# Kernel tuning notes

Measured on AMD Instinct MI355X. Metric: run time of the kernel, lower is better.

## Reference

```python
import math
import jax, jax.numpy as jnp
from jax import lax

D_MODEL = 1024
BATCH = 2
SEQ = 8192
DEPTH = 1
DEC_BATCH = 32
DEC_SEQ = 8
PAST_LEN = 8192
PAGE_SIZE = 128

N_HEADS = 8
N_KV = 2
HEAD_DIM = 64
HPG = N_HEADS // N_KV
CMP_LEN = 32
CMP_STRIDE = 16
SEL_BLOCK = 64
N_SEL = 16
WINDOW = 512
Q_BLOCK = 128
SSM_WIDTH = 512
SSM_GROUP = 16
N_SSM_GROUPS = SSM_WIDTH // SSM_GROUP
SSM_STATE = 64
N_KEYS = 128
N_EXPERTS = N_KEYS * N_KEYS
PEER_HEADS = 8
PEER_DK = 128
PEER_TOPK = 16
PEER_BLOCK = 128

NSA_WIDTH = N_HEADS * HEAD_DIM
KV_WIDTH = N_KV * HEAD_DIM
MIX_WIDTH = NSA_WIDTH + SSM_WIDTH
GATE_WIDTH = 3 * N_HEADS
IN_SIZES = [NSA_WIDTH] + [KV_WIDTH] * 6 + [GATE_WIDTH, SSM_WIDTH, SSM_WIDTH]
IN_COLS = sum(IN_SIZES)
IN_SPLITS = [sum(IN_SIZES[:i + 1]) for i in range(len(IN_SIZES) - 1)]
EPS = 1e-6
NEG = -1e30
FORCE = 1e4


def rmsnorm(x, g):
    xf = x.astype(jnp.float32)
    y = xf * lax.rsqrt(jnp.mean(xf * xf, axis=-1, keepdims=True) + EPS) * g.astype(jnp.float32)
    return y.astype(x.dtype)


def project(x, norm_g, w_in):
    B, T = x.shape[:2]
    h = rmsnorm(x, norm_g) @ w_in
    q, kc, vc, ks, vs, kw, vw, gt, u, z = jnp.split(h, IN_SPLITS, axis=-1)
    q = q.reshape(B, T, N_KV, HPG, HEAD_DIM)
    kv = [t.reshape(B, T, N_KV, HEAD_DIM) for t in (kc, vc, ks, vs, kw, vw)]
    return q, kv, gt, u, z


def compress(kv, w1, w2, pe):
    B, L = kv.shape[:2]
    n_cmp = (L - CMP_LEN) // CMP_STRIDE + 1
    R = CMP_LEN // CMP_STRIDE
    n_chunk = n_cmp + R - 1
    chunks = kv[:, :n_chunk * CMP_STRIDE].reshape(B, n_chunk, CMP_STRIDE, N_KV, HEAD_DIM)
    w1r = w1.reshape(R, CMP_STRIDE, HEAD_DIM, HEAD_DIM)
    per = pe.reshape(R, CMP_STRIDE, HEAD_DIM)
    hid = sum(jnp.einsum('bnsgd,sde->bnge', chunks[:, r:r + n_cmp] + per[r][:, None, :], w1r[r],
                         preferred_element_type=jnp.float32) for r in range(R))
    return jnp.einsum('bnge,ef->bngf', jax.nn.gelu(hid), w2.astype(jnp.float32))


def to_blocks(k):
    B, L = k.shape[:2]
    n_blk = -(-L // SEL_BLOCK)
    k = jnp.pad(k, ((0, 0), (0, n_blk * SEL_BLOCK - L), (0, 0), (0, 0)))
    return k.reshape(B, n_blk, SEL_BLOCK, N_KV, HEAD_DIM).transpose(0, 3, 1, 2, 4)


def nsa_attend(q, gates, t_pos, k_cmp, v_cmp, k_blk, v_blk, k_win, v_win, win_pos):
    f32 = jnp.float32
    B, Tq = q.shape[:2]
    scale = HEAD_DIM ** -0.5
    n_cmp = k_cmp.shape[1]
    cmp_start = jnp.arange(n_cmp, dtype=jnp.int32) * CMP_STRIDE
    cmp_ok = (cmp_start + CMP_LEN - 1)[None, :] <= t_pos[:, None]
    s = jnp.einsum('btghd,bngd->btghn', q, k_cmp, preferred_element_type=f32) * scale
    s = jnp.where(cmp_ok[None, :, None, None, :], s, NEG)
    p_cmp = jax.nn.softmax(s, axis=-1) * jnp.any(cmp_ok, axis=-1)[None, :, None, None, None]
    o_cmp = jnp.einsum('btghn,bngd->btghd', p_cmp, v_cmp.astype(f32))
    n_blk = k_blk.shape[2]
    blk_start = jnp.arange(n_blk, dtype=jnp.int32) * SEL_BLOCK
    cover = ((cmp_start[:, None] < blk_start[None, :] + SEL_BLOCK)
             & (cmp_start[:, None] + CMP_LEN > blk_start[None, :])).astype(f32)
    imp = jnp.einsum('btghn,ns->btgs', p_cmp, cover)
    cur = t_pos // SEL_BLOCK
    bid = jnp.arange(n_blk, dtype=jnp.int32)
    forced = (bid[None, :] == 0) | (bid[None, :] == cur[:, None]) | (bid[None, :] == cur[:, None] - 1)
    imp = jnp.where(forced[None, :, None, :], FORCE, imp)
    imp = jnp.where((blk_start[None, :] <= t_pos[:, None])[None, :, None, :], imp, NEG)
    n_top = min(N_SEL, n_blk)
    _, top = lax.top_k(imp, n_top)
    bi = jnp.arange(B)[:, None, None, None]
    gi = jnp.arange(N_KV)[None, None, :, None]
    kg = k_blk[bi, gi, top].reshape(B, Tq, N_KV, n_top * SEL_BLOCK, HEAD_DIM)
    vg = v_blk[bi, gi, top].reshape(B, Tq, N_KV, n_top * SEL_BLOCK, HEAD_DIM)
    tok = (top[..., None] * SEL_BLOCK + jnp.arange(SEL_BLOCK, dtype=jnp.int32)).reshape(B, Tq, N_KV, n_top * SEL_BLOCK)
    sel_ok = tok <= t_pos[None, :, None, None]
    s = jnp.einsum('btghd,btgmd->btghm', q, kg, preferred_element_type=f32) * scale
    s = jnp.where(sel_ok[:, :, :, None, :], s, NEG)
    o_sel = jnp.einsum('btghm,btgmd->btghd', jax.nn.softmax(s, axis=-1), vg.astype(f32))
    dist = t_pos[:, None] - win_pos[None, :]
    win_ok = (dist >= 0) & (dist <= WINDOW) & (win_pos[None, :] >= 0)
    s = jnp.einsum('btghd,bwgd->btghw', q, k_win, preferred_element_type=f32) * scale
    s = jnp.where(win_ok[None, :, None, None, :], s, NEG)
    o_win = jnp.einsum('btghw,bwgd->btghd', jax.nn.softmax(s, axis=-1), v_win.astype(f32))
    g = jax.nn.sigmoid(gates.astype(f32)).reshape(B, Tq, N_KV, HPG, 3)
    o = g[..., 0:1] * o_cmp + g[..., 1:2] * o_sel + g[..., 2:3] * o_win
    return o.reshape(B, Tq, NSA_WIDTH)


def nsa_prompt(q, gates, kc, vc, ks, vs, kw, vw, w1, w2, pe):
    B, T = q.shape[:2]
    k_cmp = compress(kc, w1[0], w2[0], pe[0])
    v_cmp = compress(vc, w1[1], w2[1], pe[1])
    k_blk, v_blk = to_blocks(ks), to_blocks(vs)
    pad = ((0, 0), (WINDOW, 0), (0, 0), (0, 0))
    kwp, vwp = jnp.pad(kw, pad), jnp.pad(vw, pad)

    def body(i):
        s0 = i * Q_BLOCK
        qb = lax.dynamic_slice_in_dim(q, s0, Q_BLOCK, axis=1)
        gb = lax.dynamic_slice_in_dim(gates, s0, Q_BLOCK, axis=1)
        kb = lax.dynamic_slice_in_dim(kwp, s0, WINDOW + Q_BLOCK, axis=1)
        vb = lax.dynamic_slice_in_dim(vwp, s0, WINDOW + Q_BLOCK, axis=1)
        t_pos = s0 + jnp.arange(Q_BLOCK, dtype=jnp.int32)
        win_pos = s0 - WINDOW + jnp.arange(WINDOW + Q_BLOCK, dtype=jnp.int32)
        return nsa_attend(qb, gb, t_pos, k_cmp, v_cmp, k_blk, v_blk, kb, vb, win_pos)

    out = lax.map(body, jnp.arange(T // Q_BLOCK, dtype=jnp.int32))
    return out.transpose(1, 0, 2, 3).reshape(B, T, NSA_WIDTH)


def nsa_sample(q, gates, kc, vc, ks, vs, kw, vw, cache_kv_l, cache_win_l, page_table, w1, w2, pe):
    DB, T = q.shape[:2]
    past = cache_kv_l[page_table]
    past = past.reshape(DB, -1, 4, N_KV, HEAD_DIM)
    past_len = past.shape[1]
    new = jnp.stack([kc, vc, ks, vs], axis=2)
    full = jnp.concatenate([past, new.astype(past.dtype)], axis=1)
    k_cmp = compress(full[:, :, 0], w1[0], w2[0], pe[0])
    v_cmp = compress(full[:, :, 1], w1[1], w2[1], pe[1])
    k_blk, v_blk = to_blocks(full[:, :, 2]), to_blocks(full[:, :, 3])
    wb = cache_win_l.shape[1]
    win_all = jnp.concatenate([cache_win_l, jnp.stack([kw, vw], axis=2).astype(cache_win_l.dtype)], axis=1)
    win_pos = past_len - wb + jnp.arange(wb + T, dtype=jnp.int32)
    t_pos = past_len + jnp.arange(T, dtype=jnp.int32)
    out = nsa_attend(q, gates, t_pos, k_cmp, v_cmp, k_blk, v_blk, win_all[:, :, 0], win_all[:, :, 1], win_pos)
    return out, new, win_all[:, -wb:]


def _ssm_combine(left, right):
    a1, b1 = left
    a2, b2 = right
    return (a1 * a2, a2 * b1 + b2)


def s5_mixer(u, z, h0, lam_re, lam_im, log_dt, b_re, b_im, c_re, c_im, d_skip):
    f32 = jnp.float32
    B, T = u.shape[:2]
    uf = u.reshape(B, T, N_SSM_GROUPS, SSM_GROUP).astype(f32)
    lam = lax.complex(lam_re.astype(f32), lam_im.astype(f32))
    dt = jnp.exp(log_dt.astype(f32))[:, None]
    lam_bar = jnp.exp(lam * dt)
    b_bar = ((lam_bar - 1.0) / lam)[..., None] * lax.complex(b_re.astype(f32), b_im.astype(f32))
    bu = jnp.einsum('gph,btgh->btgp', b_bar, uf.astype(jnp.complex64))
    a = jnp.broadcast_to(lam_bar, bu.shape)
    a_cum, b_cum = lax.associative_scan(_ssm_combine, (a, bu), axis=1)
    h = a_cum * h0[:, None] + b_cum
    cm = lax.complex(c_re.astype(f32), c_im.astype(f32))
    y = jnp.einsum('ghp,btgp->btgh', cm, h).real + d_skip.astype(f32) * uf
    y = y.reshape(B, T, SSM_WIDTH)
    out = jax.nn.gelu(y) * jax.nn.sigmoid(z.astype(f32))
    return out, h[:, -1]


def peer(xn, w_q, sub_k1, sub_k2, u_tab, v_tab):
    f32 = jnp.float32
    n = xn.shape[0]
    pad = (-n) % PEER_BLOCK
    xp = jnp.pad(xn, ((0, pad), (0, 0))).reshape(-1, PEER_BLOCK, D_MODEL)

    def blk(xb):
        q = (xb @ w_q).astype(f32).reshape(PEER_BLOCK, PEER_HEADS, 2, PEER_DK // 2)
        s1 = jnp.einsum('thd,hkd->thk', q[:, :, 0], sub_k1.astype(f32))
        s2 = jnp.einsum('thd,hkd->thk', q[:, :, 1], sub_k2.astype(f32))
        v1, i1 = lax.top_k(s1, PEER_TOPK)
        v2, i2 = lax.top_k(s2, PEER_TOPK)
        cand = (v1[..., :, None] + v2[..., None, :]).reshape(PEER_BLOCK, PEER_HEADS, PEER_TOPK * PEER_TOPK)
        cid = (i1[..., :, None] * N_KEYS + i2[..., None, :]).reshape(PEER_BLOCK, PEER_HEADS, PEER_TOPK * PEER_TOPK)
        sv, si = lax.top_k(cand, PEER_TOPK)
        eid = jnp.take_along_axis(cid, si, axis=-1)
        gate = jax.nn.softmax(sv, axis=-1)
        act = jax.nn.gelu(jnp.einsum('thkd,td->thk', u_tab[eid], xb, preferred_element_type=f32))
        return jnp.einsum('thk,thkd->td', gate * act, v_tab[eid].astype(f32))

    return lax.map(blk, xp).reshape(-1, D_MODEL)[:n]


def channel_mix(x, norm_g, w_q, sub_k1, sub_k2, u_tab, v_tab):
    B, T, D = x.shape
    y = peer(rmsnorm(x, norm_g).reshape(B * T, D), w_q, sub_k1, sub_k2, u_tab, v_tab)
    return x + y.reshape(B, T, D).astype(x.dtype)


def setup_inputs(seed: int = 0) -> dict:
    key = jax.random.key(seed)
    ks = jax.random.split(key, 32)
    f32 = jnp.float32
    n_pages = PAST_LEN // PAGE_SIZE
# ... rest of the reference not shown
```

## Files before the change

kernel.hip:

```cpp
#include <hip/hip_runtime.h>
#include <hip/hip_cooperative_groups.h>
#include <cstdio>
#include <cstdint>
namespace cg = cooperative_groups;

#ifndef MEGA
#define MEGA 0
#endif

#define LAS __attribute__((address_space(3)))
typedef unsigned short bf16_t;
typedef short bf16x8 __attribute__((ext_vector_type(8)));
typedef float f32x4 __attribute__((ext_vector_type(4)));
typedef float f32x2 __attribute__((ext_vector_type(2)));
typedef unsigned u32x4 __attribute__((ext_vector_type(4)));
typedef unsigned u32x2 __attribute__((ext_vector_type(2)));
typedef unsigned u32x4a8 __attribute__((ext_vector_type(4), aligned(8)));
typedef unsigned u32x6 __attribute__((ext_vector_type(6)));
typedef float f32x16 __attribute__((ext_vector_type(16)));
typedef float f32x32 __attribute__((ext_vector_type(32)));
typedef float f32x2v __attribute__((ext_vector_type(2)));
typedef __bf16 bf16x2_t __attribute__((ext_vector_type(2)));

constexpr int DM = 1024, TP = 8192, MP = 16384, MS = 256, MT = MP + MS;
// ... 76 lines not shown
struct EpiProj {
    static constexpr bool PERM = true, AFTER_DRAIN = false;
    bf16_t* H; float* out; bf16_t* KST; bf16_t* KWT;
    __device__ __forceinline__ void operator()(const f32x4 (&acc)[2][2][4][2], const Unit& u, int wr, int wc, int fr, int fq) const {
        const int pn = u.pn; const float sc = pn < 2 ? C2 : 1.f;
#pragma unroll
        for (int ai = 0; ai < 2; ++ai)
#pragma unroll
            for (int m = 0; m < 4; ++m) {
                const int r = u.pm * BM + ai * HALF + wr * 64 + m * 16 + fr;
#pragma unroll
                for (int bj = 0; bj < 2; ++bj) {
                    const int col0 = pn * BM + bj * HALF + wc * 32 + 8 * fq;
                    const f32x4 v0 = acc[ai][bj][m][0] * sc, v1 = acc[ai][bj][m][1] * sc;
                    u32x4 w; w.x = cvtpk(v0[0], v0[1]); w.y = cvtpk(v0[2], v0[3]); w.z = cvtpk(v1[0], v1[1]); w.w = cvtpk(v1[2], v1[3]);
                    { const int cs = col0 - HC_KS, cw = col0 - HC_KW;
                      if (r < MP && cs >= 0 && cs < 128) *(u32x4*)(KST + (((size_t)((r >> 13) * 2 + (cs >> 6)) * 512 + ((r & 8191) >> 4)) * 2 + ((cs & 63) >> 5)) * 512 + (fq * 16 + fr) * 8) = w;
                      else if (r < MP && cw >= 0 && cw < 128) *(u32x4*)(KWT + (((size_t)((r >> 13) * 2 + (cw >> 6)) * 512 + ((r & 8191) >> 4)) * 2 + ((cw & 63) >> 5)) * 512 + (fq * 16 + fr) * 8) = w;
                      else *(u32x4*)(H + hoff(r, col0)) = w; }
                    if (pn == 2 || pn == 3) {
                        float* o = (r < MP) ? out + O_KVP + (size_t)r * 512 + (col0 - 512) : out + O_KVS + (size_t)(r - MP) * 512 + (col0 - 512);
                        *(f32x4*)o = v0; *(f32x4*)(o + 4) = v1;
                    } else if (pn == 4) {
                        const int wcl = col0 - 1024;
                        if (r < MP) { const int b = r >> 13, t = r & 8191; if (t >= 7680) { float* o = out + O_WINP + ((size_t)(b * 512 + (t - 7680))) * 256 + wcl; *(f32x4*)o = v0; *(f32x4*)(o + 4) = v1; } }
                        else { const int rs = r - MP, db = rs >> 3, tt = rs & 7; float* o = out + O_WINS + ((size_t)(db * 512 + 504 + tt)) * 256 + wcl; *(f32x4*)o = v0; *(f32x4*)(o + 4) = v1; }
                    }
                }
            }
    }
};
struct EpiRes {
    static constexpr bool PERM = true, AFTER_DRAIN = false;
    const float* xp; const float* xs; float* Y;
    __device__ __forceinline__ void operator()(const f32x4 (&acc)[2][2][4][2], const Unit& u, int wr, int wc, int fr, int fq) const {
#pragma unroll
        for (int ai = 0; ai < 2; ++ai)
#pragma unroll
            for (int m = 0; m < 4; ++m) {
                const int r = u.pm * BM + ai * HALF + wr * 64 + m * 16 + fr;
                const float* xr = (r < MP) ? xp + (size_t)r * DM : xs + (size_t)(r - MP) * DM;
#pragma unroll
                for (int bj = 0; bj < 2; ++bj) {
                    const int col0 = u.pn * BM + bj * HALF + wc * 32 + 8 * fq;
                    const f32x4 a = *(const f32x4*)(xr + col0), b = *(const f32x4*)(xr + col0 + 4);
                    *(f32x4*)(Y + (size_t)r * DM + col0) = a + acc[ai][bj][m][0]; *(f32x4*)(Y + (size_t)r * DM + col0 + 4) = b + acc[ai][bj][m][1];
                }
            }
    }
};
struct EpiBf {
    static constexpr bool PERM = true, AFTER_DRAIN = false;
    bf16_t* O; int ldc;
    __device__ __forceinline__ void operator()(const f32x4 (&acc)[2][2][4][2], const Unit& u, int wr, int wc, int fr, int fq) const {
#pragma unroll
        for (int ai = 0; ai < 2; ++ai)
#pragma unroll
            for (int m = 0; m < 4; ++m) {
                const int r = u.pm * BM + ai * HALF + wr * 64 + m * 16 + fr;
#pragma unroll
                for (int bj = 0; bj < 2; ++bj) {
                    const int col0 = u.pn * BM + bj * HALF + wc * 32 + 8 * fq;
                    const f32x4 v0 = acc[ai][bj][m][0], v1 = acc[ai][bj][m][1];
                    u32x4 w; w.x = cvtpk(v0[0], v0[1]); w.y = cvtpk(v0[2], v0[3]); w.z = cvtpk(v1[0], v1[1]); w.w = cvtpk(v1[2], v1[3]);
                    *(u32x4*)(O + (size_t)r * ldc + col0) = w;
                }
            }
    }
};

template <class Epi, class Sched, bool ALIGN_EPI = false, bool SP2 = false>
__device__ __forceinline__ void gemm_phase(PG8_LAS unsigned char* lds, const Gemm g, const Sched& S, const Epi& E) {
    int tid_ = threadIdx.x; asm volatile("" : "+v"(tid_));
    const int tid = tid_, wid = __builtin_amdgcn_readfirstlane(tid >> 6), lane = tid & 63, wr = wid >> 2, wc = wid & 3, fr = lane & 15, fq = lane >> 4;
    const int K = g.K, nt = K / BK;
    unsigned voffA[2], voffB[2];
#pragma unroll
    for (int i = 0; i < 2; ++i) { int R, C; stage_rc(tid * 16 + i * 8192, R, C); const int Rb = Epi::PERM ? ((R & ~31) + perm32(R & 31)) : R;
        voffA[i] = (unsigned)(R * K + C) * 2u; voffB[i] = (unsigned)(Rb * K + C) * 2u; }
// ... 109 lines not shown
}

struct Ctx {
    int tid, lane, wave, gw, ngw;
    LAS unsigned char* lds;
};
#define IN_F(i) ((const float*)P.in[i])
#define WSP(T, off) ((T*)(P.ws + (off)))

constexpr size_t ROWSC_OFF = (size_t)16 << 20;
__device__ __forceinline__ int srccol_win(int n) { return n < 1280 ? n : (n < 2304 ? n + 24 : (n < 2328 ? n - 1024 : -1)); }
__device__ __forceinline__ void tr_item(const float* W, int Nsrc, bf16_t* WT, int pitch, int nb, int kb, int mode, LAS float* scr, int lane) {
    const int k0 = kb * 64, n0 = nb * 32;
    const int n = n0 + (lane & 31); const int sc = mode == 0 ? srccol_win(n) : n;
    float tv[32];
#pragma unroll
    for (int i = 0; i < 32; ++i) { const int kk = 2 * i + (lane >> 5); tv[i] = sc >= 0 ? W[(size_t)(k0 + kk) * Nsrc + sc] : 0.f; }
#pragma unroll
    for (int i = 0; i < 32; ++i) { const int kk = 2 * i + (lane >> 5); scr[kk * 33 + (lane & 31)] = tv[i]; }
    LDS_FENCE();
    const int c = lane & 7;
#pragma unroll
    for (int j = 0; j < 4; ++j) { const int nn = (lane >> 3) + 8 * j; const LAS float* s = scr + (8 * c) * 33 + nn;
        u32x4 o; o.x = cvtpk(s[0 * 33], s[1 * 33]); o.y = cvtpk(s[2 * 33], s[3 * 33]); o.z = cvtpk(s[4 * 33], s[5 * 33]); o.w = cvtpk(s[6 * 33], s[7 * 33]);
        if (mode == 2) { const int nr = n0 + nn, kk = k0 + 8 * c; *(u32x4*)(WT + ((size_t)(nr >> 4) * 64 + (kk >> 5)) * 512 + ((((kk & 31) >> 3) * 16) + (nr & 15)) * 8) = o; }
        else *(u32x4*)(WT + (size_t)(n0 + nn) * pitch + k0 + 8 * c) = o; }
    LDS_FENCE();
}
__device__ __forceinline__ void rms_load(const float* xrow, f32x4 (&v)[4], int lane) {
    const f32x4* xr = (const f32x4*)xrow + lane;
#pragma unroll
    for (int j = 0; j < 4; ++j) v[j] = xr[64 * j];
}
__device__ __forceinline__ void rms_row(const f32x4 (&v)[4], const float* g, bf16_t* orow, int lane) {
    float s = 0.f;
#pragma unroll
    for (int j = 0; j < 4; ++j) s += (v[j].x * v[j].x + v[j].y * v[j].y) + (v[j].z * v[j].z + v[j].w * v[j].w);
    const float rinv = rsqrtf(wave_sum(s) * (1.f / DM) + 1e-6f);
    u32x2* o8 = (u32x2*)orow + lane;
#pragma unroll
    for (int j = 0; j < 4; ++j) { const f32x4 gv = ((const f32x4*)g)[lane + 64 * j]; u32x2 w; w.x = cvtpk(v[j].x * rinv * gv.x, v[j].y * rinv * gv.y); w.y = cvtpk(v[j].z * rinv * gv.z, v[j].w * rinv * gv.w); o8[64 * j] = w; }
}
__device__ __forceinline__ void ssm_bbf_item(const Params& P, int g, int nt, int lane);
__device__ __forceinline__ void conv_tables(const Params& P, int idx, int cnt, int lane, int lo, int hi);
constexpr int CONV_P0 = 2048;
__device__ __forceinline__ void phase0(const Params& P, const Ctx& C) {
    LAS float* scr = (LAS float*)(C.lds + C.wave * 8448);
    {
        f32x4 v[4]; { const int m = C.gw < MT ? C.gw : 0; rms_load(m < MP ? IN_F(0) + (size_t)m * DM : IN_F(1) + (size_t)(m - MP) * DM, v, C.lane); }
#pragma unroll 1
        for (int m = C.gw; m < MT; m += C.ngw) {
            f32x4 vn[4]; { const int mn = m + C.ngw < MT ? m + C.ngw : m; rms_load(mn < MP ? IN_F(0) + (size_t)mn * DM : IN_F(1) + (size_t)(mn - MP) * DM, vn, C.lane); }
            asm volatile("" ::: "memory");
            rms_row(v, IN_F(6), WSP(bf16_t, WS_XN) + (size_t)m * DM, C.lane);
#pragma unroll
            for (int j = 0; j < 4; ++j) v[j] = vn[j];
        }
    }
    constexpr int I_IN = 80 * 16, I_O = 32 * 16, I_Q = 32 * 16, I_W1 = 2 * 2 * 32, I_W2 = 2 * 2, I_BPE = 64, I_BBF = 32 * 8;
    constexpr int NIT = I_IN + I_O + I_Q + I_W1 + I_W2 + I_BPE + I_BBF;
    for (int it = C.gw; it < NIT; it += C.ngw) {
        int r = it;
        if (r < I_IN) { tr_item(IN_F(7), 2328, WSP(bf16_t, WS_WIN_T), 1024, r / 16, r % 16, 0, scr, C.lane); continue; } r -= I_IN;
        if (r < I_O) { tr_item(IN_F(19), 1024, WSP(bf16_t, WS_WOUT_T), 1024, r / 16, r % 16, 1, scr, C.lane); continue; } r -= I_O;
        if (r < I_BBF) { ssm_bbf_item(P, r >> 3, r & 7, C.lane); continue; } r -= I_BBF;
        if (r < I_BPE) {
// ... 190 lines not shown
__device__ __forceinline__ void vt_task(const Params& P, int task, LAS bf16_t* tile, int lane) {
    const int blk = task & 127, g = (task >> 7) & 1, b = (task >> 8) & 1, src = task >> 9;
    const bf16_t* Hh = WSP(bf16_t, WS_H); const int rrow = b * TP + blk * 64 + lane, col0 = (src ? HC_VW : HC_VS) + g * 64;
#pragma unroll
    for (int i = 0; i < 8; ++i) { const u32x4 v = *(const u32x4*)(Hh + hoff(rrow, col0 + 8 * i)); LAS unsigned* d = (LAS unsigned*)(tile + lane * 66 + 8 * i); d[0] = v.x; d[1] = v.y; d[2] = v.z; d[3] = v.w; }
    LDS_FENCE();
    bf16_t* dst = WSP(bf16_t, src ? WS_VWT : WS_VST) + (size_t)(b * 2 + g) * 64 * TP;
#pragma unroll
    for (int i = 0; i < 8; ++i) {
        unsigned w[4];
#pragma unroll
        for (int j = 0; j < 4; ++j) { const int pp0 = 8 * i + 2 * j, pp1 = pp0 + 1;
            const int k0 = (pp0 & ~31) + 16 * ((pp0 >> 2) & 1) + 4 * ((pp0 & 31) >> 3) + (pp0 & 3), k1 = (pp1 & ~31) + 16 * ((pp1 >> 2) & 1) + 4 * ((pp1 & 31) >> 3) + (pp1 & 3);
            w[j] = (unsigned)tile[k0 * 66 + lane] | ((unsigned)tile[k1 * 66 + lane] << 16); }
        *(u32x4*)(dst + (size_t)((blk * 2 + (i >> 2)) * 4 + (lane >> 4)) * 512 + ((i & 3) * 16 + (lane & 15)) * 8) = (u32x4){w[0], w[1], w[2], w[3]};
    }
    LDS_FENCE();
}
__device__ __forceinline__ void kmax_task(const Params& P, int task, int lane) {
    const int blk = task & 127, g = (task >> 7) & 1, b = task >> 8;
    const bf16_t* Hh = WSP(bf16_t, WS_H); float s = 0.f;
#pragma unroll
    for (int i = 0; i < 8; ++i) { const int tk = blk * 64 + lane; const u32x4 v = *(const u32x4*)(WSP(bf16_t, WS_KST) + (((size_t)(b * 2 + g) * 512 + (tk >> 4)) * 2 + (i >> 2)) * 512 + ((i & 3) * 16 + (tk & 15)) * 8);
        s += bflo(v.x) * bflo(v.x) + bfhi(v.x) * bfhi(v.x) + bflo(v.y) * bflo(v.y) + bfhi(v.y) * bfhi(v.y) + bflo(v.z) * bflo(v.z) + bfhi(v.z) * bfhi(v.z) + bflo(v.w) * bflo(v.w) + bfhi(v.w) * bfhi(v.w); }
    s = wave_max(s);
    if (lane == 0) atomicMax(WSP(unsigned, WS_CTL) + 16 + b * 2 + g, __float_as_uint(s));
}
__device__ __forceinline__ void phase2(const Params& P, const Ctx& C) {
    for (int t = blockIdx.x; t < 34 * 16; t += gridDim.x) compress_btask(P, C, t >> 4, t & 15);
    __syncthreads();
    constexpr int N_SSM = 8192, N_VT = 1024, N_KM = 512, NT = N_SSM + N_VT + N_KM;
    LAS unsigned char* wl = C.lds + C.wave * 12288;
    for (;;) {
        int r0 = 0; if (C.lane == 0) r0 = (int)__hip_atomic_fetch_add(WSP(unsigned, WS_CTL) + 2, 4u, __ATOMIC_RELAXED, __HIP_MEMORY_SCOPE_AGENT);
        r0 = __builtin_amdgcn_readfirstlane(r0); if (r0 >= NT) break;
#pragma unroll 1
        for (int i = 0; i < 4; ++i) { int r = r0 + i; if (r >= NT) break;
            if (r < N_SSM) { ssm1_task(P, r, (LAS float*)wl, C.lane); continue; } r -= N_SSM;
            if (r < N_VT) { vt_task(P, r, (LAS bf16_t*)wl, C.lane); continue; } r -= N_VT;
            kmax_task(P, r, C.lane); }
    }
}

constexpr int AT_IMP = 32768;
__device__ __forceinline__ void attn_tile64(const Params& P, const Ctx& C, int b, int g, int qt) {
    int lane = C.lane; asm volatile("" : "+v"(lane));
    const int w = C.wave, c = lane & 15, q = lane >> 4, head = c & 3;
    LAS unsigned char* lds = C.lds;
    LAS float* imp = (LAS float*)(lds + AT_IMP + w * 8192);
    LAS unsigned char* ob = lds + AT_IMP + w * 8192 + 4096;
    const bf16_t* H = WSP(bf16_t, WS_H);
    const size_t mb = (size_t)b * TP; const int t64 = 64 * qt, t0 = t64 + 8 * w;
#pragma unroll
    for (int i = 0; i < 4; ++i) *(LAS f32x4*)(imp + (lane * 4 + i) * 4) = (f32x4){0.f, 0.f, 0.f, 0.f};
    int tl[2], tpos[2], nv[2]; float cbq[2];
    bf16x8 bq[2][2];
    const float kmax = sqrtf(__uint_as_float(WSP(unsigned, WS_CTL)[16 + b * 2 + g]));
#pragma unroll
    for (int ct = 0; ct < 2; ++ct) { tl[ct] = 4 * ct + (c >> 2); tpos[ct] = t0 + tl[ct]; nv[ct] = tpos[ct] >= 31 ? ((tpos[ct] - 31) >> 4) + 1 : 0;
        float n2 = 0.f;
#pragma unroll
        for (int ks = 0; ks < 2; ++ks) { bq[ct][ks] = *(const bf16x8*)(H + hoff((int)mb + tpos[ct], (g * 4 + head) * 64 + 32 * ks + 8 * q));
            const u32x4 v = __builtin_bit_cast(u32x4, bq[ct][ks]);
            n2 += bflo(v.x) * bflo(v.x) + bfhi(v.x) * bfhi(v.x) + bflo(v.y) * bflo(v.y) + bfhi(v.y) * bfhi(v.y) + bflo(v.z) * bflo(v.z) + bfhi(v.z) * bfhi(v.z) + bflo(v.w) * bflo(v.w) + bfhi(v.w) * bfhi(v.w); }
        cbq[ct] = sqrtf(sum32(sum16(n2))) * kmax; }
    float gate[2][3];
#pragma unroll
    for (int ct = 0; ct < 2; ++ct) {
#pragma unroll
        for (int i = 0; i < 3; ++i) gate[ct][i] = sigmoidf_(bf2f(H[hoff((int)mb + tpos[ct], HC_G + (g * 4 + head) * 3 + i)])); }
// ... 327 lines not shown
        }
    }
    bf16_t* A = WSP(bf16_t, WS_AMIX) + (size_t)m * DM + g * 256;
#pragma unroll
    for (int h = 0; h < 4; ++h) A[h * 64 + lane] = (bf16_t)(cvtpk(out[h], 0.f) & 0xffffu);
}
__device__ __forceinline__ void phase3(const Params& P, const Ctx& C) {
    LAS unsigned char* wl = C.lds + C.wave * 17408;
    constexpr int N_SA = 512, N_S2 = 8192 + 1024;
#define QPOP(word) ({ int r_ = 0; if (C.lane == 0) r_ = (int)__hip_atomic_fetch_add(WSP(unsigned, WS_CTL) + (word), 1u, __ATOMIC_RELAXED, __HIP_MEMORY_SCOPE_AGENT); __builtin_amdgcn_readfirstlane(r_); })
    const bool sample_block = (gridDim.x >= 128) && (blockIdx.x < 64);
    if (sample_block) { for (;;) { const int r = QPOP(3); if (r >= N_SA) break; sample_attn_task(P, r, wl, C.lane); } }
    else {
        LAS int* tsel = (LAS int*)(C.lds + 131072);
        for (;;) {
            __syncthreads();
            if (C.tid == 0) tsel[0] = (int)__hip_atomic_fetch_add(WSP(unsigned, WS_CTL) + 4, 1u, __ATOMIC_RELAXED, __HIP_MEMORY_SCOPE_AGENT);
            __syncthreads();
            const int r = tsel[0]; if (r >= 512) break;
            const int pg = r & 3; attn_tile64(P, C, pg >> 1, pg & 1, 127 - (r >> 2));
        }
        __syncthreads();
        if (gridDim.x < 128) { for (;;) { const int r = QPOP(3); if (r >= N_SA) break; sample_attn_task(P, r, wl, C.lane); } }
    }
    for (;;) { int r0 = 0; if (C.lane == 0) r0 = (int)__hip_atomic_fetch_add(WSP(unsigned, WS_CTL) + 12, 4u, __ATOMIC_RELAXED, __HIP_MEMORY_SCOPE_AGENT);
        r0 = __builtin_amdgcn_readfirstlane(r0); if (r0 >= N_S2) break;
#pragma unroll 1
        for (int i = 0; i < 4; ++i) if (r0 + i < N_S2) ssm2_task(P, r0 + i, wl, C.lane); }
#undef QPOP
}

__device__ __forceinline__ void phase5(const Params& P, const Ctx& C) {
    {
        f32x4 v[4]; rms_load(WSP(float, WS_Y1) + (size_t)(C.gw < MT ? C.gw : 0) * DM, v, C.lane);
#pragma unroll 1
        for (int m = C.gw; m < MT; m += C.ngw) {
            f32x4 vn[4]; rms_load(WSP(float, WS_Y1) + (size_t)(m + C.ngw < MT ? m + C.ngw : m) * DM, vn, C.lane);
            asm volatile("" ::: "memory");
            rms_row(v, IN_F(20), WSP(bf16_t, WS_XN) + (size_t)m * DM, C.lane);
#pragma unroll
            for (int j = 0; j < 4; ++j) v[j] = vn[j];
        }
    }
}

__device__ __forceinline__ unsigned f2key(float f) { const unsigned b = __float_as_uint(f); return b ^ ((unsigned)((int)b >> 31) | 0x80000000u); }
__device__ __forceinline__ float key2f(unsigned k) { const unsigned b = (k & 0x80000000u) ? (k ^ 0x80000000u) : ~k; return __uint_as_float(b); }
__device__ __forceinline__ unsigned umax_(unsigned a, unsigned b) { return a > b ? a : b; }
__device__ __forceinline__ unsigned umin_(unsigned a, unsigned b) { return a < b ? a : b; }
template <int N> __device__ __forceinline__ void sort_desc(unsigned (&v)[N]) {
#pragma unroll
    for (int k = 2; k <= N; k <<= 1)
#pragma unroll
        for (int j = k >> 1; j > 0; j >>= 1)
#pragma unroll
            for (int i = 0; i < N; ++i) { const int l = i ^ j; if (l > i) { const bool desc = ((i & k) == 0); const unsigned a = v[i], b = v[l]; const unsigned mx = umax_(a, b), mn = umin_(a, b); v[i] = desc ? mx : mn; v[l] = desc ? mn : mx; } }
}
template <int xm> __device__ __forceinline__ void merge16_xor(unsigned (&v)[16], int lane) {
    unsigned t[16];
#pragma unroll
    for (int i = 0; i < 16; ++i) t[i] = (xm == 16) ? pxu16(v[15 - i], lane) : pxu32(v[15 - i], lane);
#pragma unroll
    for (int i = 0; i < 16; ++i) v[i] = umax_(v[i], t[i]);
#pragma unroll
    for (int j = 8; j > 0; j >>= 1)
#pragma unroll
        for (int i = 0; i < 16; ++i) { const int l = i ^ j; if (l > i) { const unsigned a = v[i], b = v[l]; v[i] = umax_(a, b); v[l] = umin_(a, b); } }
}
__device__ __forceinline__ float reduce4h(const float (&d)[4], int lane) {
    float r2[2], r3;
// ... 28 lines not shown
            if (q == 0) { LAS u32x4* d = (LAS u32x4*)(TK + ((c * 4 + hl) * 2 + side) * 16);
#pragma unroll
                for (int i = 0; i < 4; ++i) d[i] = (u32x4){t16[4 * i], t16[4 * i + 1], t16[4 * i + 2], t16[4 * i + 3]}; }
        }
        LDS_FENCE();
        {
            const LAS unsigned* t1 = TK + ((c * 4 + q) * 2 + 0) * 16; const LAS unsigned* t2 = t1 + 16;
            float a1[16], a2[16];
#pragma unroll
            for (int i = 0; i < 16; ++i) { a1[i] = key2f(t1[i] & ~127u); a2[i] = key2f(t2[i] & ~127u); }
            unsigned cv[64]; int n = 0;
#pragma unroll
            for (int i = 0; i < 16; ++i)
#pragma unroll
                for (int j = 0; j < 16; ++j) if ((i + 1) * (j + 1) <= 16) { cv[n] = (f2key(a1[i] + a2[j]) & ~255u) | (unsigned)(255 - (i * 16 + j)); ++n; }
#pragma unroll
            for (int i = 50; i < 64; ++i) cv[i] = 0u;
            sort_desc<64>(cv);
            float sv[16], mxv, sum = 0.f; int eidk[16];
#pragma unroll
            for (int k = 0; k < 16; ++k) { const int flat = 255 - (int)(cv[k] & 255u); sv[k] = key2f(cv[k] & ~255u);
                const int i1 = 127 - (int)(t1[flat >> 4] & 127u), i2 = 127 - (int)(t2[flat & 15] & 127u); eidk[k] = i1 * 128 + i2; }
            mxv = sv[0];
#pragma unroll
            for (int k = 0; k < 16; ++k) { sv[k] = __expf(sv[k] - mxv); sum += sv[k]; }
            const float rs = 1.f / sum; const float* svr = (const float*)(P.ws + WS_VT + ROWSC_OFF);
#pragma unroll
            for (int k = 0; k < 16; ++k) EW[c * 128 + (4 * hh + q) * 16 + k] = (__float_as_uint(sv[k] * rs * svr[eidk[k]]) & 0xFFFFC000u) | (unsigned)eidk[k];
        }
        LDS_FENCE();
    }
}
__device__ __forceinline__ void peer_gather(const Params& P, int j0, int nT, int w, const LAS unsigned* EWblk, int lane, int xr, int xm, LAS int* xflag) {
    const bf16_t* XN = WSP(bf16_t, WS_XN); const unsigned char* UT = P.ws + WS_UT; const unsigned char* VT = P.ws + WS_VT; const float* Y1 = WSP(float, WS_Y1);
    const float* sur = (const float*)(P.ws + WS_UT + ROWSC_OFF);
    const int ksel = ((lane >> 4) & 1) * 2 + ((lane >> 3) & 1);
    const bool hf = lane >> 5; const int ll = lane & 31;
    const LAS u32x4* EWq = (const LAS u32x4*)EWblk + (hf ? 1 : 0);
    const int ntok = 2 * nT + (xr >= 0 ? 1 : 0), G = 16 * ntok;
    if (ntok == 0) return;
#define EWI(g_) (((((g_) >> 4) < 2 * nT ? 8 * ((g_) >> 4) + w : xr) << 5) + (((g_) & 15) << 1))
#define ROW6(T, w) (*(const u32x4*)((T) + (((w) & 0x3FFFu) * 512u + 16u * (unsigned)ll)))
#define PEER_LOAD(g_, w_, u_, v_) do { const u32x4 w_ = EWq[EWI(g_)]; _Pragma("unroll") for (int i = 0; i < 4; ++i) u_[i] = ROW6(UT, w_[i]); _Pragma("unroll") for (int i = 0; i < 4; ++i) v_[i] = ROW6(VT, w_[i]); \
        const unsigned ws_ = ksel == 0 ? w_[0] : (ksel == 1 ? w_[1] : (ksel == 2 ? w_[2] : w_[3])); s##u_ = sur[ws_ & 0x3FFFu]; } while (0)
#define PEER_WAITX(g_) do { if (xr >= 0 && (g_) == G - 16) { while (__hip_atomic_load(xflag, __ATOMIC_ACQUIRE, __HIP_MEMORY_SCOPE_WORKGROUP) < 2) __builtin_amdgcn_s_sleep(4); } } while (0)
#define PEER_STEP(kg_, wX, uX, vX, wY, uY, vY) do { { const int gn = tk * 16 + (kg_) + 1; PEER_WAITX(gn); PEER_LOAD((gn < G - 1 ? gn : G - 1), wY, uY, vY); } \
            asm volatile("" ::: "memory"); \
            float d[4]; \
            _Pragma("unroll") for (int i = 0; i < 4; ++i) { f32x2v s2 = {0.f, 0.f}; \
                _Pragma("unroll") for (int dw = 0; dw < 4; ++dw) { \
                    s2 = __builtin_elementwise_fma(__builtin_amdgcn_cvt_scalef32_pk_f32_fp4(uX[i][dw], 1.0f, 0), xf2[4 * dw], s2); s2 = __builtin_elementwise_fma(__builtin_amdgcn_cvt_scalef32_pk_f32_fp4(uX[i][dw], 1.0f, 1), xf2[4 * dw + 1], s2); \
                    s2 = __builtin_elementwise_fma(__builtin_amdgcn_cvt_scalef32_pk_f32_fp4(uX[i][dw], 1.0f, 2), xf2[4 * dw + 2], s2); s2 = __builtin_elementwise_fma(__builtin_amdgcn_cvt_scalef32_pk_f32_fp4(uX[i][dw], 1.0f, 3), xf2[4 * dw + 3], s2); } \
                d[i] = s2.x + s2.y; } \
            const float g = gelu_fast(reduce4h(d, lane) * s##uX);     \
            const u32x4 wX = EWq[EWI(tk * 16 + (kg_))];     \
            _Pragma("unroll") for (int i = 0; i < 4; ++i) { const float gi = __builtin_bit_cast(float, __builtin_amdgcn_ds_bpermute(((lane & 32) + (i >> 1) * 16 + (i & 1) * 8) * 4, __builtin_bit_cast(int, g))); \
                const float wgt = __uint_as_float(wX[i] & 0xFFFFC000u) * gi; const f32x2v w2 = {wgt, wgt}; \
                _Pragma("unroll") for (int dw = 0; dw < 4; ++dw) { \
                    out2[4 * dw] = __builtin_elementwise_fma(w2, __builtin_amdgcn_cvt_scalef32_pk_f32_fp4(vX[i][dw], 1.0f, 0), out2[4 * dw]); out2[4 * dw + 1] = __builtin_elementwise_fma(w2, __builtin_amdgcn_cvt_scalef32_pk_f32_fp4(vX[i][dw], 1.0f, 1), out2[4 * dw + 1]); \
                    out2[4 * dw + 2] = __builtin_elementwise_fma(w2, __builtin_amdgcn_cvt_scalef32_pk_f32_fp4(vX[i][dw], 1.0f, 2), out2[4 * dw + 2]); out2[4 * dw + 3] = __builtin_elementwise_fma(w2, __builtin_amdgcn_cvt_scalef32_pk_f32_fp4(vX[i][dw], 1.0f, 3), out2[4 * dw + 3]); } } } while (0)
    u32x4 uA[4], vA[4], uB[4], vB[4]; float suA, suB;
    PEER_WAITX(0);
    PEER_LOAD(0, wA, uA, vA);
#pragma unroll 1
    for (int tk = 0; tk < ntok; ++tk) {
        const int m = tk < 2 * nT ? 16 * ((int)blockIdx.x + (int)gridDim.x * (j0 + (tk >> 1))) + 8 * (tk & 1) + w : xm;
        f32x2v xf2[16], out2[16];
#pragma unroll
        for (int i = 0; i < 8; ++i) { const u32x2 xw = *(const u32x2*)(XN + (size_t)m * DM + 128 * i + 4 * ll); xf2[2 * i] = (f32x2v){bflo(xw.x), bfhi(xw.x)}; xf2[2 * i + 1] = (f32x2v){bflo(xw.y), bfhi(xw.y)}; }
#pragma unroll
        for (int i = 0; i < 16; ++i) out2[i] = (f32x2v){0.f, 0.f};
#pragma unroll 1
        for (int kk = 0; kk < 8; ++kk) {
            PEER_STEP(2 * kk, wA, uA, vA, wB, uB, vB);
            PEER_STEP(2 * kk + 1, wB, uB, vB, wA, uA, vA);
        }
        float out[32];
#pragma unroll
        for (int j = 0; j < 16; ++j) { out[2 * j] = out2[j].x; out[2 * j + 1] = out2[j].y; }
        float o16[16];
#pragma unroll
        for (int p = 0; p < 16; ++p) { const float snd = hf ? out[p] : out[16 + p], kp = hf ? out[16 + p] : out[p]; o16[p] = kp + __uint_as_float(pxu32(__float_as_uint(snd), lane)); }
        const int cb = 512 * (int)hf + 4 * ll;
        const float* yr = Y1 + (size_t)m * DM + cb; float y[16]; float ss = 0.f;
#pragma unroll
        for (int j4 = 0; j4 < 4; ++j4) { const f32x4 a = *(const f32x4*)(yr + 128 * j4);
#pragma unroll
            for (int j = 0; j < 4; ++j) { y[4 * j4 + j] = a[j] + o16[4 * j4 + j]; ss += y[4 * j4 + j] * y[4 * j4 + j]; } }
        const float rinv = rsqrtf(wave_sum(ss) * (1.f / DM) + 1e-6f);
        const float* gf = IN_F(26) + cb; float* orow = ((m < MP) ? P.out + O_YP + (size_t)m * DM : P.out + O_YS + (size_t)(m - MP) * DM) + cb;
#pragma unroll
        for (int j4 = 0; j4 < 4; ++j4) { const f32x4 g4 = *(const f32x4*)(gf + 128 * j4);
            *(f32x4*)(orow + 128 * j4) = (f32x4){y[4 * j4] * rinv * g4[0], y[4 * j4 + 1] * rinv * g4[1], y[4 * j4 + 2] * rinv * g4[2], y[4 * j4 + 3] * rinv * g4[3]}; }
    }
#undef ROW6
#undef PEER_LOAD
#undef PEER_STEP
#undef PEER_WAITX
#undef EWI
}
__device__ __forceinline__ void phase7(const Params& P, const Ctx& C) {
    LAS unsigned* TK = (LAS unsigned*)(C.lds + C.wave * 8192); LAS unsigned* EWblk = (LAS unsigned*)(C.lds + 65536);
    const int npt = MP / 16, nb = (int)gridDim.x, b = (int)blockIdx.x;
#pragma unroll 1
    for (int r = 0; ; ++r) {
        const int j0 = 4 * r, first = b + nb * j0, left = first < npt ? (npt - 1 - first) / nb + 1 : 0, nT = left < 4 ? left : 4, s = b + nb * r;
        const bool hs = s < MS;
        if (nT == 0 && !hs) break;
        LAS int* xflag = (LAS int*)(C.lds + 65536 + 5 * 8192);
        if (C.tid == 0) *xflag = 0;
        if (C.wave < 2 * nT) peer_select(P, b + nb * (j0 + (C.wave >> 1)), C.wave & 1, TK, EWblk + (C.wave >> 1) * 2048, C.lane);
        __syncthreads();
        if (hs && C.wave < 2) { peer_select(P, npt + (s >> 4), C.wave, TK, EWblk + nT * 2048, C.lane);
            if (C.lane == 0) __hip_atomic_fetch_add(xflag, 1, __ATOMIC_RELEASE, __HIP_MEMORY_SCOPE_WORKGROUP); }
        peer_gather(P, j0, nT, C.wave, EWblk, C.lane, (hs && C.wave == 7) ? nT * 16 + (s & 15) : -1, MP + s, xflag);
        __syncthreads();
    }
}

__device__ __forceinline__ void conv_tables(const Params& P, int idx, int cnt, int lane, int lo, int hi) {
        const int hf = lane >> 5, ll = lane & 31;
#pragma unroll 1
        for (int tb = 0; tb < 2; ++tb) {
            const float* s = IN_F(24 + tb); unsigned char* d = P.ws + (tb ? WS_VT : WS_UT); float* rsc = (float*)(d + ROWSC_OFF);
            f32x4 v[8];
            { const float* sr = s + (size_t)(2 * (lo + idx < hi ? lo + idx : lo) + hf) * DM + 4 * ll;
#pragma unroll
              for (int i = 0; i < 8; ++i) v[i] = *(const f32x4*)(sr + 128 * i); }
#pragma unroll 1
            for (int rp = lo + idx; rp < hi; rp += cnt) {
                f32x4 vn[8];
// ... 38 lines not shown
        if (C.tid == 0) tsel[0] = (int)__hip_atomic_fetch_add(WSP(unsigned, WS_CTL) + 20 + MODE, 1u, __ATOMIC_RELAXED, __HIP_MEMORY_SCOPE_AGENT);
        __syncthreads();
        const int t = tsel[0]; if (t >= 256) break;
        const int r0 = 32 * (t >> 5), c0 = 32 * (t & 31), k0 = 128 * w;
        f32x4 acc[2][2];
#pragma unroll
        for (int nt = 0; nt < 2; ++nt)
#pragma unroll
            for (int mt = 0; mt < 2; ++mt) acc[nt][mt] = (f32x4){0.f, 0.f, 0.f, 0.f};
        bf16x8 af[2][4], bf[2][4];
#pragma unroll
        for (int ks = 0; ks < 4; ++ks) {
#pragma unroll
            for (int nt = 0; nt < 2; ++nt) af[nt][ks] = *(const bf16x8*)(Wt + (size_t)(c0 + 16 * nt + c) * DM + k0 + 32 * ks + 8 * q);
#pragma unroll
            for (int mt = 0; mt < 2; ++mt) bf[mt][ks] = *(const bf16x8*)(X + (size_t)(MP + r0 + 16 * mt + c) * DM + k0 + 32 * ks + 8 * q); }
#pragma unroll
        for (int ks = 0; ks < 4; ++ks)
#pragma unroll
            for (int nt = 0; nt < 2; ++nt)
#pragma unroll
                for (int mt = 0; mt < 2; ++mt) acc[nt][mt] = MFMA16(af[nt][ks], bf[mt][ks], acc[nt][mt]);
        __syncthreads();
#pragma unroll
        for (int nt = 0; nt < 2; ++nt)
#pragma unroll
            for (int mt = 0; mt < 2; ++mt) *(LAS f32x4*)(red + ((w * 4 + nt * 2 + mt) * 64 + lane) * 4) = acc[nt][mt];
        __syncthreads();
        if (w < 4) {
            const int nt = w >> 1, mt = w & 1; f32x4 s = (f32x4){0.f, 0.f, 0.f, 0.f};
#pragma unroll
            for (int ww = 0; ww < 8; ++ww) s = s + *(const LAS f32x4*)(red + ((ww * 4 + w) * 64 + lane) * 4);
            const int row = r0 + 16 * mt + c, n = c0 + 16 * nt + 4 * q;
            if (MODE == 0) { const f32x4 xr = *(const f32x4*)(IN_F(1) + (size_t)row * DM + n); *(f32x4*)(WSP(float, WS_Y1) + (size_t)(MP + row) * DM + n) = xr + s; }
            else { u32x2 wv; wv.x = cvtpk(s[0], s[1]); wv.y = cvtpk(s[2], s[3]); *(u32x2*)(WSP(bf16_t, WS_QP) + (size_t)(MP + row) * DM + n) = wv; }
        }
    }
    __syncthreads();
}
__device__ __forceinline__ void phase4(const Params& P, const Ctx& C) {
    pg8::Gemm g{WSP(bf16_t, WS_AMIX), WSP(bf16_t, WS_WOUT_T), MP, DM, DM}; pg8::StaticOrder S; S.init(MP, DM, gridDim.x, blockIdx.x);
    pg8::EpiRes E{IN_F(0), IN_F(1), WSP(float, WS_Y1)};
    pg8::gemm_phase<pg8::EpiRes, pg8::StaticOrder, true, true>(C.lds, g, S, E);
    sample_rows_gemm<0>(P, C, WSP(bf16_t, WS_AMIX), WSP(bf16_t, WS_WOUT_T));
}
__device__ __forceinline__ void phase6(const Params& P, const Ctx& C) {
    pg8::Gemm g{WSP(bf16_t, WS_XN), WSP(bf16_t, WS_WQ_T), MP, DM, DM}; pg8::StaticOrder S; S.init(MP, DM, gridDim.x, blockIdx.x);
    pg8::EpiBf E{WSP(bf16_t, WS_QP), DM};
    pg8::gemm_phase<pg8::EpiBf, pg8::StaticOrder, true, true>(C.lds, g, S, E);
    sample_rows_gemm<1>(P, C, WSP(bf16_t, WS_XN), WSP(bf16_t, WS_WQ_T));
}

__device__ __forceinline__ Ctx make_ctx(unsigned char* lds) {
    Ctx C; int t_ = threadIdx.x; asm volatile("" : "+v"(t_)); C.tid = t_; C.lane = C.tid & 63; C.wave = __builtin_amdgcn_readfirstlane(C.tid >> 6); C.gw = blockIdx.x * 8 + C.wave; C.ngw = gridDim.x * 8; C.lds = (LAS unsigned char*)lds; return C;
}
#define XB_TMO      128
#define XB_XCNT(j)  (256  + 64 * (j))
#define XB_XSUB(j)  (1280 + 64 * (j))
#define XB_XGEN(j)  (2304 + 64 * (j))
#define XB_TOP      3328
#define XB_TOPGEN   3392
#define XCD_BAR_WORDS 3456
#define XB_SPIN_CAP (1u << 18)
__device__ __forceinline__ unsigned xb_ld(unsigned* p)              { return __hip_atomic_load(p, __ATOMIC_RELAXED, __HIP_MEMORY_SCOPE_AGENT); }
__device__ __forceinline__ unsigned xb_add(unsigned* p, unsigned v) { return __hip_atomic_fetch_add(p, v, __ATOMIC_RELAXED, __HIP_MEMORY_SCOPE_AGENT); }
__device__ __forceinline__ unsigned xb_xcc_id() { return (unsigned)__builtin_amdgcn_s_getreg((3 << 11) | 20) & 0xFu; }
#define XB_SPIN(cond, bar) do { unsigned _sp = 0; while (cond) { __builtin_amdgcn_s_sleep(1); \
    if ((++_sp & 255u) == 0u) { if (xb_ld(&(bar)[XB_TMO])) break; if (_sp > XB_SPIN_CAP) { atomicAdd(&(bar)[XB_TMO], 1u); break; } } } } while (0)
struct XcdBarrier { unsigned* bar; unsigned x; volatile LAS unsigned* st; };
__device__ __forceinline__ XcdBarrier xcd_barrier_post(unsigned* bar, volatile LAS unsigned* st) {
    XcdBarrier b; b.bar = bar; b.x = xb_xcc_id(); b.st = st;
    if (threadIdx.x == 0) (void)xb_add(&bar[XB_XCNT(b.x)], 1u);
    return b;
}
__device__ __forceinline__ void xcd_barrier_complete(unsigned* bar, unsigned x, unsigned& nloc, unsigned& nx) {
// ... 78 lines not shown
```

Measured before the change: 1.206 ms.

## Store residual Y1 in bf16, prefetch PEER rows, and enlarge work-steal chunks

The intermediate residual stream Y1 is now stored as bf16 instead of fp32 in the out-projection epilogue and in the sample-row path, and it is read back as bf16 in the RMSNorm phase and the PEER gather. This halves that buffer's write and read traffic but loses precision in the residual that feeds the final output. The PEER gather also prefetches the next token's normalized row and hoists the final-norm gains into registers. Separately, the dynamic work-stealing chunk size in one phase grows from 4 to 8 tasks.

```diff
diff --git a/kernel.hip b/kernel.hip
--- a/kernel.hip
+++ b/kernel.hip
@@ -132,7 +132,7 @@
 };
 struct EpiRes {
     static constexpr bool PERM = true, AFTER_DRAIN = false;
-    const float* xp; const float* xs; float* Y;
+    const float* xp; const float* xs; bf16_t* Y;
     __device__ __forceinline__ void operator()(const f32x4 (&acc)[2][2][4][2], const Unit& u, int wr, int wc, int fr, int fq) const {
 #pragma unroll
         for (int ai = 0; ai < 2; ++ai)
@@ -144,7 +144,8 @@
                 for (int bj = 0; bj < 2; ++bj) {
                     const int col0 = u.pn * BM + bj * HALF + wc * 32 + 8 * fq;
                     const f32x4 a = *(const f32x4*)(xr + col0), b = *(const f32x4*)(xr + col0 + 4);
-                    *(f32x4*)(Y + (size_t)r * DM + col0) = a + acc[ai][bj][m][0]; *(f32x4*)(Y + (size_t)r * DM + col0 + 4) = b + acc[ai][bj][m][1];
+                    const f32x4 ya = a + acc[ai][bj][m][0], yb = b + acc[ai][bj][m][1];
+                    *(u32x4*)(Y + (size_t)r * DM + col0) = (u32x4){cvtpk(ya[0], ya[1]), cvtpk(ya[2], ya[3]), cvtpk(yb[0], yb[1]), cvtpk(yb[2], yb[3])};
                 }
             }
     }
@@ -320,6 +321,11 @@
 #pragma unroll
     for (int j = 0; j < 4; ++j) v[j] = xr[64 * j];
 }
+__device__ __forceinline__ void rms_load_bf(const bf16_t* xrow, f32x4 (&v)[4], int lane) {
+    const u32x2* xr = (const u32x2*)xrow + lane;
+#pragma unroll
+    for (int j = 0; j < 4; ++j) { const u32x2 w = xr[64 * j]; v[j] = (f32x4){bflo(w.x), bfhi(w.x), bflo(w.y), bfhi(w.y)}; }
+}
 __device__ __forceinline__ void rms_row(const f32x4 (&v)[4], const float* g, bf16_t* orow, int lane) {
     float s = 0.f;
 #pragma unroll
@@ -576,10 +582,10 @@
     constexpr int N_SSM = 8192, N_VT = 1024, N_KM = 512, NT = N_SSM + N_VT + N_KM;
     LAS unsigned char* wl = C.lds + C.wave * 12288;
     for (;;) {
-        int r0 = 0; if (C.lane == 0) r0 = (int)__hip_atomic_fetch_add(WSP(unsigned, WS_CTL) + 2, 4u, __ATOMIC_RELAXED, __HIP_MEMORY_SCOPE_AGENT);
+        int r0 = 0; if (C.lane == 0) r0 = (int)__hip_atomic_fetch_add(WSP(unsigned, WS_CTL) + 2, 8u, __ATOMIC_RELAXED, __HIP_MEMORY_SCOPE_AGENT);
         r0 = __builtin_amdgcn_readfirstlane(r0); if (r0 >= NT) break;
 #pragma unroll 1
-        for (int i = 0; i < 4; ++i) { int r = r0 + i; if (r >= NT) break;
+        for (int i = 0; i < 8; ++i) { int r = r0 + i; if (r >= NT) break;
             if (r < N_SSM) { ssm1_task(P, r, (LAS float*)wl, C.lane); continue; } r -= N_SSM;
             if (r < N_VT) { vt_task(P, r, (LAS bf16_t*)wl, C.lane); continue; } r -= N_VT;
             kmax_task(P, r, C.lane); }
@@ -973,10 +979,10 @@
 
 __device__ __forceinline__ void phase5(const Params& P, const Ctx& C) {
     {
-        f32x4 v[4]; rms_load(WSP(float, WS_Y1) + (size_t)(C.gw < MT ? C.gw : 0) * DM, v, C.lane);
+        f32x4 v[4]; rms_load_bf(WSP(bf16_t, WS_Y1) + (size_t)(C.gw < MT ? C.gw : 0) * DM, v, C.lane);
 #pragma unroll 1
         for (int m = C.gw; m < MT; m += C.ngw) {
-            f32x4 vn[4]; rms_load(WSP(float, WS_Y1) + (size_t)(m + C.ngw < MT ? m + C.ngw : m) * DM, vn, C.lane);
+            f32x4 vn[4]; rms_load_bf(WSP(bf16_t, WS_Y1) + (size_t)(m + C.ngw < MT ? m + C.ngw : m) * DM, vn, C.lane);
             asm volatile("" ::: "memory");
             rms_row(v, IN_F(20), WSP(bf16_t, WS_XN) + (size_t)m * DM, C.lane);
 #pragma unroll
@@ -1071,7 +1077,7 @@
     }
 }
 __device__ __forceinline__ void peer_gather(const Params& P, int j0, int nT, int w, const LAS unsigned* EWblk, int lane, int xr, int xm, LAS int* xflag) {
-    const bf16_t* XN = WSP(bf16_t, WS_XN); const unsigned char* UT = P.ws + WS_UT; const unsigned char* VT = P.ws + WS_VT; const float* Y1 = WSP(float, WS_Y1);
+    const bf16_t* XN = WSP(bf16_t, WS_XN); const unsigned char* UT = P.ws + WS_UT; const unsigned char* VT = P.ws + WS_VT; const bf16_t* Y1 = WSP(bf16_t, WS_Y1);
     const float* sur = (const float*)(P.ws + WS_UT + ROWSC_OFF);
     const int ksel = ((lane >> 4) & 1) * 2 + ((lane >> 3) & 1);
     const bool hf = lane >> 5; const int ll = lane & 31;
@@ -1099,14 +1105,28 @@
                     out2[4 * dw] = __builtin_elementwise_fma(w2, __builtin_amdgcn_cvt_scalef32_pk_f32_fp4(vX[i][dw], 1.0f, 0), out2[4 * dw]); out2[4 * dw + 1] = __builtin_elementwise_fma(w2, __builtin_amdgcn_cvt_scalef32_pk_f32_fp4(vX[i][dw], 1.0f, 1), out2[4 * dw + 1]); \
                     out2[4 * dw + 2] = __builtin_elementwise_fma(w2, __builtin_amdgcn_cvt_scalef32_pk_f32_fp4(vX[i][dw], 1.0f, 2), out2[4 * dw + 2]); out2[4 * dw + 3] = __builtin_elementwise_fma(w2, __builtin_amdgcn_cvt_scalef32_pk_f32_fp4(vX[i][dw], 1.0f, 3), out2[4 * dw + 3]); } } } while (0)
     u32x4 uA[4], vA[4], uB[4], vB[4]; float suA, suB;
+#define TOKROW(tk_) ((tk_) < 2 * nT ? 16 * ((int)blockIdx.x + (int)gridDim.x * (j0 + ((tk_) >> 1))) + 8 * ((tk_) & 1) + w : xm)
+    f32x4 gfin[4];
+#pragma unroll
+    for (int j4 = 0; j4 < 4; ++j4) gfin[j4] = *(const f32x4*)(IN_F(26) + 512 * (int)hf + 4 * ll + 128 * j4);
+    u32x2 xnx[8];
+    { const int m0_ = TOKROW(0);
+#pragma unroll
+      for (int i = 0; i < 8; ++i) xnx[i] = *(const u32x2*)(XN + (size_t)m0_ * DM + 128 * i + 4 * ll); }
     PEER_WAITX(0);
     PEER_LOAD(0, wA, uA, vA);
 #pragma unroll 1
     for (int tk = 0; tk < ntok; ++tk) {
-        const int m = tk < 2 * nT ? 16 * ((int)blockIdx.x + (int)gridDim.x * (j0 + (tk >> 1))) + 8 * (tk & 1) + w : xm;
+        const int m = TOKROW(tk);
         f32x2v xf2[16], out2[16];
 #pragma unroll
-        for (int i = 0; i < 8; ++i) { const u32x2 xw = *(const u32x2*)(XN + (size_t)m * DM + 128 * i + 4 * ll); xf2[2 * i] = (f32x2v){bflo(xw.x), bfhi(xw.x)}; xf2[2 * i + 1] = (f32x2v){bflo(xw.y), bfhi(xw.y)}; }
+        for (int i = 0; i < 8; ++i) { const u32x2 xw = xnx[i]; xf2[2 * i] = (f32x2v){bflo(xw.x), bfhi(xw.x)}; xf2[2 * i + 1] = (f32x2v){bflo(xw.y), bfhi(xw.y)}; }
+        { const int mn_ = TOKROW(tk + 1 < ntok ? tk + 1 : tk);
+#pragma unroll
+          for (int i = 0; i < 8; ++i) xnx[i] = *(const u32x2*)(XN + (size_t)mn_ * DM + 128 * i + 4 * ll); }
+        u32x2 yb[4];
+#pragma unroll
+        for (int j4 = 0; j4 < 4; ++j4) yb[j4] = *(const u32x2*)(Y1 + (size_t)m * DM + 512 * (int)hf + 4 * ll + 128 * j4);
 #pragma unroll
         for (int i = 0; i < 16; ++i) out2[i] = (f32x2v){0.f, 0.f};
 #pragma unroll 1
@@ -1121,21 +1141,22 @@
 #pragma unroll
         for (int p = 0; p < 16; ++p) { const float snd = hf ? out[p] : out[16 + p], kp = hf ? out[16 + p] : out[p]; o16[p] = kp + __uint_as_float(pxu32(__float_as_uint(snd), lane)); }
         const int cb = 512 * (int)hf + 4 * ll;
-        const float* yr = Y1 + (size_t)m * DM + cb; float y[16]; float ss = 0.f;
-#pragma unroll
-        for (int j4 = 0; j4 < 4; ++j4) { const f32x4 a = *(const f32x4*)(yr + 128 * j4);
+        float y[16]; float ss = 0.f;
+#pragma unroll
+        for (int j4 = 0; j4 < 4; ++j4) { const u32x2 aw = yb[j4]; const f32x4 a = {bflo(aw.x), bfhi(aw.x), bflo(aw.y), bfhi(aw.y)};
 #pragma unroll
             for (int j = 0; j < 4; ++j) { y[4 * j4 + j] = a[j] + o16[4 * j4 + j]; ss += y[4 * j4 + j] * y[4 * j4 + j]; } }
         const float rinv = rsqrtf(wave_sum(ss) * (1.f / DM) + 1e-6f);
-        const float* gf = IN_F(26) + cb; float* orow = ((m < MP) ? P.out + O_YP + (size_t)m * DM : P.out + O_YS + (size_t)(m - MP) * DM) + cb;
-#pragma unroll
-        for (int j4 = 0; j4 < 4; ++j4) { const f32x4 g4 = *(const f32x4*)(gf + 128 * j4);
+        float* orow = ((m < MP) ? P.out + O_YP + (size_t)m * DM : P.out + O_YS + (size_t)(m - MP) * DM) + cb;
+#pragma unroll
+        for (int j4 = 0; j4 < 4; ++j4) { const f32x4 g4 = gfin[j4];
             *(f32x4*)(orow + 128 * j4) = (f32x4){y[4 * j4] * rinv * g4[0], y[4 * j4 + 1] * rinv * g4[1], y[4 * j4 + 2] * rinv * g4[2], y[4 * j4 + 3] * rinv * g4[3]}; }
     }
 #undef ROW6
 #undef PEER_LOAD
 #undef PEER_STEP
 #undef PEER_WAITX
+#undef TOKROW
 #undef EWI
 }
 __device__ __forceinline__ void phase7(const Params& P, const Ctx& C) {
@@ -1240,7 +1261,7 @@
 #pragma unroll
             for (int ww = 0; ww < 8; ++ww) s = s + *(const LAS f32x4*)(red + ((ww * 4 + w) * 64 + lane) * 4);
             const int row = r0 + 16 * mt + c, n = c0 + 16 * nt + 4 * q;
-            if (MODE == 0) { const f32x4 xr = *(const f32x4*)(IN_F(1) + (size_t)row * DM + n); *(f32x4*)(WSP(float, WS_Y1) + (size_t)(MP + row) * DM + n) = xr + s; }
+            if (MODE == 0) { const f32x4 xr = *(const f32x4*)(IN_F(1) + (size_t)row * DM + n); const f32x4 y = xr + s; u32x2 wy; wy.x = cvtpk(y[0], y[1]); wy.y = cvtpk(y[2], y[3]); *(u32x2*)(WSP(bf16_t, WS_Y1) + (size_t)(MP + row) * DM + n) = wy; }
             else { u32x2 wv; wv.x = cvtpk(s[0], s[1]); wv.y = cvtpk(s[2], s[3]); *(u32x2*)(WSP(bf16_t, WS_QP) + (size_t)(MP + row) * DM + n) = wv; }
         }
     }
@@ -1248,7 +1269,7 @@
 }
 __device__ __forceinline__ void phase4(const Params& P, const Ctx& C) {
     pg8::Gemm g{WSP(bf16_t, WS_AMIX), WSP(bf16_t, WS_WOUT_T), MP, DM, DM}; pg8::StaticOrder S; S.init(MP, DM, gridDim.x, blockIdx.x);
-    pg8::EpiRes E{IN_F(0), IN_F(1), WSP(float, WS_Y1)};
+    pg8::EpiRes E{IN_F(0), IN_F(1), WSP(bf16_t, WS_Y1)};
     pg8::gemm_phase<pg8::EpiRes, pg8::StaticOrder, true, true>(C.lds, g, S, E);
     sample_rows_gemm<0>(P, C, WSP(bf16_t, WS_AMIX), WSP(bf16_t, WS_WOUT_T));
 }
```

After: 1.174 ms. 2.6% less time.
